# Optimization experiments

Measured on AMD Instinct MI355X. Metric: run time of the kernel, lower is better.

## Reference

```python
import math
import jax, jax.numpy as jnp
from jax import lax
import numpy as np

D_MODEL = 1024
BATCH = 32
SEQ = 256
DEPTH = 4
DEC_BATCH = 4
DEC_SEQ = 2048
PAST_LEN = 512

GRID_W = 64
NA_HEADS = 8
NA_DH = 64
NA_ROWS = 8
NA_COLS = 16
NA_QCOL_BLOCK = 16
NA_KCOL_BLOCK = 32
DIFF_HEADS = 4
DIFF_DH = 64
RET_HEADS = 8
RET_DH = 64
RET_CHUNK = 128
LRU_WIDTH = 512
LRU_BLOCKS = 8
LRU_CONV = 4
LRU_C = 8.0
N_BRANCH = 4
BRANCH_W = 512
D_FF = 4 * D_MODEL
ROPE_BASE = 10000.0
QUERY_BLOCK = 128
EPS = 1e-6
NEG_INF = -1e30

NA_W = NA_HEADS * NA_DH
DIFF_QK_W = 2 * DIFF_HEADS * DIFF_DH
DIFF_V_W = DIFF_HEADS * 2 * DIFF_DH
RET_W = RET_HEADS * RET_DH
IN_WIDTHS = (NA_W, NA_W, NA_W, DIFF_QK_W, DIFF_QK_W, DIFF_V_W, RET_W, RET_W, RET_W, RET_W, LRU_WIDTH, LRU_WIDTH, N_BRANCH * D_MODEL)
IN_WIDTH = sum(IN_WIDTHS)


def rmsnorm(x, g):
    xf = x.astype(jnp.float32)
    y = xf * lax.rsqrt(jnp.mean(jnp.square(xf), axis=-1, keepdims=True) + EPS)
    return (y * g.astype(jnp.float32)).astype(x.dtype)


def modulation(cond, ada_w, ada_b):
    m = jax.nn.silu(cond) @ ada_w + ada_b
    return [part[:, None, :] for part in jnp.split(m, 6, axis=-1)]


def split_cols(z):
    outs = []
    start = 0
    for w in IN_WIDTHS:
        outs.append(z[..., start:start + w])
        start += w
    return outs


def split_heads(z, n_heads):
    b, t, _ = z.shape
    return z.reshape(b, t, n_heads, -1).transpose(0, 2, 1, 3)


def merge_heads(z):
    b, h, t, d = z.shape
    return z.transpose(0, 2, 1, 3).reshape(b, t, h * d)


def diff_qk_heads(z):
    b, t, _ = z.shape
    return z.reshape(b, t, 2, DIFF_HEADS, DIFF_DH).transpose(0, 2, 3, 1, 4)


def axial_angles(n, dim):
    t = jnp.arange(n)
    quarter = dim // 4
    inv = ROPE_BASE ** (-jnp.arange(quarter, dtype=jnp.float32) / quarter)
    ang_r = (t // GRID_W).astype(jnp.float32)[:, None] * inv
    ang_c = (t % GRID_W).astype(jnp.float32)[:, None] * inv
    return ang_r, ang_c


def rotate(x, ang):
    x1, x2 = jnp.split(x, 2, axis=-1)
    cos = jnp.cos(ang).astype(x.dtype)
    sin = jnp.sin(ang).astype(x.dtype)
    return jnp.concatenate([x1 * cos - x2 * sin, x2 * cos + x1 * sin], axis=-1)


def axial_rope(x, ang_r, ang_c):
    xr, xc = jnp.split(x, 2, axis=-1)
    return jnp.concatenate([rotate(xr, ang_r), rotate(xc, ang_c)], axis=-1)


def dense_attention(q, k, v):
    b, h, nq, d = q.shape
    nb = nq // QUERY_BLOCK
    scale = d ** -0.5
    qb = q.reshape(b, h, nb, QUERY_BLOCK, d).transpose(2, 0, 1, 3, 4)

    def one_block(qi):
        s = jnp.einsum('bhqd,bhkd->bhqk', qi, k).astype(jnp.float32) * scale
        p = jax.nn.softmax(s, axis=-1).astype(v.dtype)
        return jnp.einsum('bhqk,bhkd->bhqd', p, v)

    o = lax.map(one_block, qb)
    return o.transpose(1, 2, 0, 3, 4).reshape(b, h, nq, d)


def diff_attention(q, k, v, lam):
    b, _, h, nq, d = q.shape
    nb = nq // QUERY_BLOCK
    scale = d ** -0.5
    qb = q.reshape(b, 2, h, nb, QUERY_BLOCK, d).transpose(3, 0, 1, 2, 4, 5)

    def one_block(qi):
        s = jnp.einsum('bchqd,bchkd->bchqk', qi, k).astype(jnp.float32) * scale
        p = jax.nn.softmax(s, axis=-1)
        a = (p[:, 0] - lam * p[:, 1]).astype(v.dtype)
        return jnp.einsum('bhqk,bhkd->bhqd', a, v)

    o = lax.map(one_block, qb)
    return o.transpose(1, 2, 0, 3, 4).reshape(b, h, nq, v.shape[-1])


def neighbourhood_attention(q, k, v, k_ctx, v_ctx, rpb):
    b, h, n, d = q.shape
    rows = n // GRID_W
    kr = min(NA_ROWS, rows)
    ncb = GRID_W // NA_QCOL_BLOCK
    nloc = kr * NA_KCOL_BLOCK
    scale = d ** -0.5
    qcol = np.arange(GRID_W).reshape(ncb, NA_QCOL_BLOCK)
    kc0 = np.clip(np.arange(ncb) * NA_QCOL_BLOCK - NA_COLS // 2, 0, GRID_W - NA_KCOL_BLOCK)
    kcol = kc0[:, None] + np.arange(NA_KCOL_BLOCK)[None, :]
    cstart = np.clip(qcol - NA_COLS // 2, 0, GRID_W - NA_COLS)
    col_ok = jnp.asarray((kcol[:, None, :] >= cstart[:, :, None]) & (kcol[:, None, :] < cstart[:, :, None] + NA_COLS))
    dc_idx = np.clip(kcol[:, None, :] - qcol[:, :, None] + NA_COLS - 1, 0, 2 * NA_COLS - 2)
    bias_cols = rpb[:, :, dc_idx]
    kg = k.reshape(b, h, rows, GRID_W, d)
    vg = v.reshape(b, h, rows, GRID_W, d)
    qg = q.reshape(b, h, rows, ncb, NA_QCOL_BLOCK, d).transpose(2, 0, 1, 3, 4, 5)

    def one_row(args):
        r, qr = args
        rs = jnp.clip(r - kr // 2, 0, rows - kr)
        k_win = lax.dynamic_slice_in_dim(kg, rs, kr, axis=2)[:, :, :, kcol].transpose(0, 1, 3, 2, 4, 5)
        v_win = lax.dynamic_slice_in_dim(vg, rs, kr, axis=2)[:, :, :, kcol].transpose(0, 1, 3, 2, 4, 5)
        dr = rs + jnp.arange(kr) - r + NA_ROWS - 1
        bias = bias_cols[:, dr].transpose(0, 2, 3, 1, 4).astype(jnp.float32)
        s_loc = jnp.einsum('bhjqd,bhjikd->bhjqik', qr, k_win).astype(jnp.float32) * scale + bias
        s_loc = jnp.where(col_ok[:, :, None, :], s_loc, NEG_INF)
        s_ctx = jnp.einsum('bhjqd,bhpd->bhjqp', qr, k_ctx).astype(jnp.float32) * scale
        s = jnp.concatenate([s_loc.reshape(b, h, ncb, NA_QCOL_BLOCK, nloc), s_ctx], axis=-1)
        p = jax.nn.softmax(s, axis=-1).astype(v.dtype)
        o_loc = jnp.einsum('bhjqn,bhjnd->bhjqd', p[..., :nloc], v_win.reshape(b, h, ncb, nloc, d))
        o_ctx = jnp.einsum('bhjqp,bhpd->bhjqd', p[..., nloc:], v_ctx)
        return o_loc + o_ctx

    o = lax.map(one_row, (jnp.arange(rows), qg))
    return o.transpose(1, 2, 0, 3, 4, 5).reshape(b, h, n, d)


def retention_chunkwise(q, k, v, log_g, s0, include_diag):
    b, h, t, _ = q.shape
    dv = v.shape[-1]
    nc = t // RET_CHUNK
    f32 = jnp.float32
    pos = jnp.arange(RET_CHUNK, dtype=f32)
    rel = pos[:, None] - pos[None, :]
    mask = rel >= 0 if include_diag else rel > 0
    lg = log_g.astype(f32)
    dmat = jnp.where(mask, jnp.exp(jnp.where(mask, rel, 0.0) * lg[:, None, None]), 0.0)
    xi = jnp.exp((pos + 1.0) * lg[:, None])[..., None]
    zeta = jnp.exp((RET_CHUNK - 1.0 - pos) * lg[:, None])[..., None]
    g_chunk = jnp.exp(RET_CHUNK * lg)[:, None, None]

    def chunks(z):
        return z.astype(f32).reshape(b, h, nc, RET_CHUNK, -1).transpose(2, 0, 1, 3, 4)

    def step(s, qkv):
        qc, kc, vc = qkv
        inner = jnp.einsum('bhnd,bhmd->bhnm', qc, kc) * dmat
        o = jnp.einsum('bhnm,bhme->bhne', inner, vc) + jnp.einsum('bhnd,bhde->bhne', qc, s) * xi
        s = g_chunk * s + jnp.einsum('bhmd,bhme->bhde', kc * zeta, vc)
        return s, o

    s_fin, o = lax.scan(step, s0.astype(f32), (chunks(q), chunks(k), chunks(v)))
    return o.transpose(1, 2, 0, 3, 4).reshape(b, h, t, dv), s_fin


def retention_bidir(q, k, v, lg_f, lg_b, s_f0, s_b0):
    o_f, s_f = retention_chunkwise(q, k, v, lg_f, s_f0, True)
    o_b, s_b = retention_chunkwise(q[:, :, ::-1], k[:, :, ::-1], v[:, :, ::-1], lg_b, s_b0, False)
    return o_f + o_b[:, :, ::-1], s_f, s_b


def centred_dwconv(x, w, bias):
    ch = x.shape[-1]
    y = lax.conv_general_dilated(x, w[:, None, :].astype(x.dtype), window_strides=(1,),
                                 padding=[((LRU_CONV - 1) // 2, LRU_CONV // 2)],
                                 dimension_numbers=('NWC', 'WIO', 'NWC'), feature_group_count=ch)
    return y + bias


def rglru_gates(x, wa, ba, wx, bx, lam):
    b, t, w = x.shape
    xf = x.astype(jnp.float32)
    xb = xf.reshape(b, t, LRU_BLOCKS, -1)
    r = jax.nn.sigmoid(jnp.einsum('btnd,nde->btne', xb, wa.astype(jnp.float32)).reshape(b, t, w) + ba.astype(jnp.float32))
    i = jax.nn.sigmoid(jnp.einsum('btnd,nde->btne', xb, wx.astype(jnp.float32)).reshape(b, t, w) + bx.astype(jnp.float32))
    log_a = -LRU_C * r * jax.nn.softplus(-lam.astype(jnp.float32))
    a = jnp.exp(log_a)
    u = jnp.sqrt(-jnp.expm1(2.0 * log_a)) * (i * xf)
    return a, u


def linear_scan(a, u, h0):
    u = u.at[:, 0].add(a[:, 0] * h0.astype(jnp.float32))

    def combine(left, right):
        a_l, u_l = left
        a_r, u_r = right
        return a_l * a_r, a_r * u_l + u_r

    _, hs = lax.associative_scan(combine, (a, u), axis=1)
    return hs


def rglru_bidir(x, p_fwd, p_bwd, h_f0, h_b0):
    a, u = rglru_gates(x, *p_fwd)
    h_f = linear_scan(a, u, h_f0)
    a, u = rglru_gates(x[:, ::-1], *p_bwd)
    h_b = linear_scan(a, u, h_b0)
    return h_f + h_b[:, ::-1], h_f[:, -1], h_b[:, -1]


def merge_branches(ys, gate_logits, w_branch, w_out):
    y = jnp.stack(ys, axis=-2)
    proj = jnp.einsum('btkw,kwd->btkd', y, w_branch)
    g = jax.nn.sigmoid(gate_logits.reshape(gate_logits.shape[:-1] + (N_BRANCH, D_MODEL)))
    return jnp.sum(g * proj, axis=-2) @ w_out


# ... rest of the reference not shown
```

## Files before the change

kernel.hip:

```cpp
#include <hip/hip_runtime.h>
#include <hip/hip_cooperative_groups.h>
#include <cstdio>
namespace cg = cooperative_groups;

#ifndef ONE_LAUNCH
#define ONE_LAUNCH 1
#endif

typedef unsigned short bf16_t;
using bf16x8 = __attribute__((ext_vector_type(8))) short;
using bf16x4 = __attribute__((ext_vector_type(4))) short;
using f32x4 = __attribute__((ext_vector_type(4))) float;
using u32x4 = __attribute__((ext_vector_type(4))) unsigned;
#define DI __device__ __forceinline__
#define MFMA16(a, b, c) __builtin_amdgcn_mfma_f32_16x16x32_bf16((a), (b), (c), 0, 0, 0)

struct P {
  const float* in[44];
  float* out;
  char* ws;
};

constexpr int D = 1024, NCTX = 8192;
constexpr int ZLD = 4160;
// ... 940 lines not shown
    for (int i = 0; i < 2; ++i) {
      rk1[i] = *(const u32x4*)(K1g + (size_t)(sr + i * 32) * ldk + sc);
      rk2[i] = *(const u32x4*)(K2g + (size_t)(sr + i * 32) * ldk + sc);
    }
#pragma unroll
    for (int i = 0; i < 4; ++i) rv[i] = *(const u32x4*)(Vg + (size_t)(sr + i * 32) * ldv + sc);
  };
  auto sstore = [&](int buf) __attribute__((always_inline)) {
    bf16_t* sb = smem + buf * STAGE_EL;
#pragma unroll
    for (int i = 0; i < 2; ++i) {
      *(u32x4*)(sb + (sr + i * 32) * LDT + sc) = rk1[i];
      *(u32x4*)(sb + (64 + sr + i * 32) * LDT + sc) = rk2[i];
    }
#pragma unroll
    for (int i = 0; i < 4; ++i) *(u32x4*)(sb + (128 + sr + i * 32) * LDT + sc) = rv[i];
  };
  const int last = ntiles - 1;
  gload(0);
  sstore(0);
  __syncthreads();
  for (int j = 0; j < ntiles; ++j) {
    gload(j + 1 < last ? j + 1 : last);
    asm volatile("" ::: "memory");
    {
      const bf16_t* sb = smem + (j & 1) * STAGE_EL;
      const bf16_t* sV = sb + 128 * LDT;
      f32x4 S1[4], S2[4];
      qk_scores(q1, sb, S1, fr, fq);
      qk_scores(q2, sb + 64 * LDT, S2, fr, fq);
      scale_scores(S1);
      scale_scores(S2);
      bf16x8 pb1[2], pb2[2];
      softmax_only(S1, O1, m1, l1, pb1);
      softmax_only(S2, O2, m2, l2, pb2);
      __builtin_amdgcn_s_setprio(1);
#pragma unroll
      for (int dt = 0; dt < 8; ++dt) {
#pragma unroll
        for (int s2 = 0; s2 < 2; ++s2) {
          const bf16_t* base = sV + (dt * 16 + fr) * LDT + 32 * s2 + 4 * fq;
          bf16x4 lo = *(const bf16x4*)base;
          bf16x4 hi = *(const bf16x4*)(base + 16);
          bf16x8 a = __builtin_shufflevector(lo, hi, 0, 1, 2, 3, 4, 5, 6, 7);
          O1[dt] = MFMA16(a, pb1[s2], O1[dt]);
          O2[dt] = MFMA16(a, pb2[s2], O2[dt]);
        }
      }
      __builtin_amdgcn_s_setprio(0);
    }
    __builtin_amdgcn_sched_barrier(0);
    sstore((j + 1) & 1);
    __syncthreads();
  }
}


DI void dense_item(const P& p, int b, int h, int qb, char* smem) {
  const int tid = otid(), lane = tid & 63, wid = tid >> 6, fr = lane & 15, fq = lane >> 4;
  const bf16_t* Z = (const bf16_t*)(p.ws + WS_Z);
  const bf16_t* VT = (const bf16_t*)(p.ws + WS_VTNA) + (size_t)(b * 512 + h * 64) * 256;
  bf16_t* Y4 = (bf16_t*)(p.ws + WS_Y4);
  const int rowbase = b * 256;
  const int qrow = rowbase + qb * 64 + wid * 16 + fr;
  bf16x8 qf[2];
#pragma unroll
  for (int ks = 0; ks < 2; ++ks) qf[ks] = *(const bf16x8*)(Z + (size_t)qrow * ZLD + ZC_NAQ + h * 64 + ks * 32 + fq * 8);
  f32x4 O[4];
#pragma unroll
  for (int dt = 0; dt < 4; ++dt) O[dt] = f32x4{0.f, 0.f, 0.f, 0.f};
  float m = -1e30f, lsum = 0.f;
  const bf16_t* Kb = Z + (size_t)rowbase * ZLD + ZC_NAK + h * 64;
  attn_loop<64, true, 2>(4,
      [&](int j, const bf16_t*& Kg, int& ldk, const bf16_t*& Vg, int& ldv) __attribute__((always_inline)) { Kg = Kb + (size_t)j * 64 * ZLD; ldk = ZLD; Vg = VT + j * 64; ldv = 256; },
      [&](int, f32x4 (&S)[4]) __attribute__((always_inline)) { scale_scores(S); }, qf, O, m, lsum, (bf16_t*)smem, tid);
  const float lt = xsum32(xsum16(lsum));
  const float inv = 1.f / lt;
#pragma unroll
  for (int dt = 0; dt < 4; ++dt)
    *(bf16x4*)(Y4 + (size_t)qrow * 2048 + h * 64 + dt * 16 + fq * 4) = pack4(O[dt][0] * inv, O[dt][1] * inv, O[dt][2] * inv, O[dt][3] * inv);
}

DI void na_item(const P& p, int l, int b, int h, int r, char* smem) {
  float* srpb = (float*)(smem + 73728);
  const int tid = otid(), lane = tid & 63, wid = tid >> 6, fr = lane & 15, fq = lane >> 4;
  const bf16_t* Z = (const bf16_t*)(p.ws + WS_Z);
  const bf16_t* VT = (const bf16_t*)(p.ws + WS_VTNA) + VT_LAT + (size_t)(b * 512 + h * 64) * 2048;
  const bf16_t* CK = (const bf16_t*)(p.ws + WS_CKNA) + (size_t)(b * 8 + h) * 32768;
  const bf16_t* CVT = (const bf16_t*)(p.ws + WS_CVNA) + (size_t)(b * 8 + h) * 32768;
  bf16_t* Y4 = (bf16_t*)(p.ws + WS_Y4);
  for (int i = tid; i < 465; i += 256) srpb[i] = p.in[19][(size_t)(l * 8 + h) * 465 + i];
  const int rowbase = NCTX + b * 2048;
  const int qcol = wid * 16 + fr;
  const int qrow = rowbase + r * 64 + qcol;
  bf16x8 qf[2];
#pragma unroll
  for (int ks = 0; ks < 2; ++ks) qf[ks] = *(const bf16x8*)(Z + (size_t)qrow * ZLD + ZC_NAQ + h * 64 + ks * 32 + fq * 8);
  f32x4 O[4];
#pragma unroll
  for (int dt = 0; dt < 4; ++dt) O[dt] = f32x4{0.f, 0.f, 0.f, 0.f};
  float m = -1e30f, lsum = 0.f;
  int rs = r - 4;
  rs = rs < 0 ? 0 : (rs > 24 ? 24 : rs);
  int cstart = qcol - 8;
  cstart = cstart < 0 ? 0 : (cstart > 48 ? 48 : cstart);
  const bf16_t* Kb = Z + (size_t)rowbase * ZLD + ZC_NAK + h * 64;
  attn_loop<64, true, 2>(16,
      [&](int j, const bf16_t*& Kg, int& ldk, const bf16_t*& Vg, int& ldv) __attribute__((always_inline)) {
        if (j < 8) { Kg = Kb + (size_t)(rs + j) * 64 * ZLD; ldk = ZLD; Vg = VT + (rs + j) * 64; ldv = 2048; }
        else { Kg = CK + (size_t)(j - 8) * 64 * 64; ldk = 64; Vg = CVT + (j - 8) * 64; ldv = 512; }
      },
      [&](int j, f32x4 (&S)[4]) __attribute__((always_inline)) {
        if (j < 8) {
          const int dr = rs + j - r + 7;
#pragma unroll
          for (int s = 0; s < 4; ++s)
#pragma unroll
            for (int i = 0; i < 4; ++i) {
              int kcol = s * 16 + fq * 4 + i;
              bool ok = (kcol >= cstart) && (kcol < cstart + 16);
              int dc = kcol - qcol + 15;
              dc = dc < 0 ? 0 : (dc > 30 ? 30 : dc);
              float bias = srpb[dr * 31 + dc];
              S[s][i] = ok ? (S[s][i] * 0.18033688f + bias * 1.44269504f) : -1e30f;
            }
        } else {
          scale_scores(S);
        }
      },
      qf, O, m, lsum, (bf16_t*)smem, tid);
  const float lt = xsum32(xsum16(lsum));
  const float inv = 1.f / lt;
#pragma unroll
  for (int dt = 0; dt < 4; ++dt)
    *(bf16x4*)(Y4 + (size_t)qrow * 2048 + h * 64 + dt * 16 + fq * 4) = pack4(O[dt][0] * inv, O[dt][1] * inv, O[dt][2] * inv, O[dt][3] * inv);
}

DI void diff_item(const P& p, int l, bool latent, int b, int h, int qb, char* smem) {
  const int tid = otid(), lane = tid & 63, wid = tid >> 6, fr = lane & 15, fq = lane >> 4;
  const bf16_t* Z = (const bf16_t*)(p.ws + WS_Z);
  const int T = latent ? 2048 : 256;
  const int rowbase = latent ? NCTX + b * 2048 : b * 256;
  const bf16_t* VT = (const bf16_t*)(p.ws + WS_VTDF) + (latent ? (size_t)VT_LAT + (size_t)(b * 512 + h * 128) * 2048 : (size_t)(b * 512 + h * 128) * 256);
  const bf16_t* CVT = (const bf16_t*)(p.ws + WS_CVDF) + (size_t)(b * 4 + h) * 65536;
  bf16_t* Y4 = (bf16_t*)(p.ws + WS_Y4);
  const int qrow = rowbase + qb * 64 + wid * 16 + fr;
  float d1 = p.in[20][l * 64 + lane] * p.in[21][l * 64 + lane];
  float d2 = p.in[22][l * 64 + lane] * p.in[23][l * 64 + lane];
  d1 = wave_sum(d1);
  d2 = wave_sum(d2);
  const float lam_init = 0.8f - 0.6f * expf(-0.3f * (float)l);
  const float lam = expf(d1) - expf(d2) + lam_init;
  const int nown = T >> 6;
  const int ntiles = nown + (latent ? 8 : 0);

  f32x4 O1[8];
  f32x4 O[8];
  {
    bf16x8 q1[2], q2[2];
#pragma unroll
    for (int ks = 0; ks < 2; ++ks) {
      q1[ks] = *(const bf16x8*)(Z + (size_t)qrow * ZLD + ZC_DFQ + h * 64 + ks * 32 + fq * 8);
      q2[ks] = *(const bf16x8*)(Z + (size_t)qrow * ZLD + ZC_DFQ + 256 + h * 64 + ks * 32 + fq * 8);
    }
#pragma unroll
    for (int dt = 0; dt < 8; ++dt) { O1[dt] = f32x4{0.f, 0.f, 0.f, 0.f}; O[dt] = f32x4{0.f, 0.f, 0.f, 0.f}; }
    float m1 = -1e30f, l1 = 0.f, m2 = -1e30f, l2 = 0.f;
    const bf16_t* Kb = Z + (size_t)rowbase * ZLD + ZC_DFK + h * 64;
    const bf16_t* CK = (const bf16_t*)(p.ws + WS_CKDF) + (size_t)((b * 2) * 4 + h) * 32768;
    diff_loop(ntiles,
        [&](int j, const bf16_t*& K1g, const bf16_t*& K2g, int& ldk, const bf16_t*& Vg, int& ldv) __attribute__((always_inline)) {
          if (j < nown) { K1g = Kb + (size_t)j * 64 * ZLD; K2g = K1g + 256; ldk = ZLD; Vg = VT + j * 64; ldv = T; }
          else { K1g = CK + (size_t)(j - nown) * 64 * 64; K2g = K1g + 4 * 32768; ldk = 64; Vg = CVT + (j - nown) * 64; ldv = 512; }
        },
        q1, q2, O1, O, m1, l1, m2, l2, (bf16_t*)smem, tid);
    const float inv1 = 1.f / xsum32(xsum16(l1));
    const float inv2 = lam / xsum32(xsum16(l2));
#pragma unroll
    for (int dt = 0; dt < 8; ++dt) {
      O[dt][0] = O1[dt][0] * inv1 - O[dt][0] * inv2;
      O[dt][1] = O1[dt][1] * inv1 - O[dt][1] * inv2;
      O[dt][2] = O1[dt][2] * inv1 - O[dt][2] * inv2;
      O[dt][3] = O1[dt][3] * inv1 - O[dt][3] * inv2;
    }
  }
  float ss = 0.f;
#pragma unroll
  for (int dt = 0; dt < 8; ++dt) ss += O[dt][0] * O[dt][0] + O[dt][1] * O[dt][1] + O[dt][2] * O[dt][2] + O[dt][3] * O[dt][3];
  ss = xsum32(xsum16(ss));
  const float rsn = rsqrtf(ss * (1.f / 128.f) + 1e-6f) * (1.f - lam_init);
  const float* gn = p.in[24] + l * 128;
#pragma unroll
  for (int dt = 0; dt < 8; ++dt) {
    int dv = dt * 16 + fq * 4;
    float4 g = *(const float4*)(gn + dv);
    *(bf16x4*)(Y4 + (size_t)qrow * 2048 + 512 + h * 128 + dv) = pack4(O[dt][0] * rsn * g.x, O[dt][1] * rsn * g.y, O[dt][2] * rsn * g.z, O[dt][3] * rsn * g.w);
  }
}

DI void ret_item(const P& p, int l, bool latent, int b, int h, int qb, char* smem) {
  bf16_t* sV0 = (bf16_t*)smem + 64 * LDT;
  const int tid = otid(), lane = tid & 63, wid = tid >> 6, fr = lane & 15, fq = lane >> 4;
  const bf16_t* Z = (const bf16_t*)(p.ws + WS_Z);
  const int T = latent ? 2048 : 256;
  const int rowbase = latent ? NCTX + b * 2048 : b * 256;
  const bf16_t* VT = (const bf16_t*)(p.ws + WS_VTRT) + (latent ? (size_t)VT_LAT + (size_t)(b * 512 + h * 64) * 2048 : (size_t)(b * 512 + h * 64) * 256);
  bf16_t* Y4 = (bf16_t*)(p.ws + WS_Y4);
  const int tq = qb * 64 + wid * 16 + fr;
  const int qrow = rowbase + tq;
  const float lgf = log1pf(-expf(p.in[25][l * 8 + h]));
  const float lgb = log1pf(-expf(p.in[26][l * 8 + h]));
  bf16x8 qf[2];
#pragma unroll
  for (int ks = 0; ks < 2; ++ks) qf[ks] = *(const bf16x8*)(Z + (size_t)qrow * ZLD + ZC_RTQ + h * 64 + ks * 32 + fq * 8);
  f32x4 O[4];
#pragma unroll
  for (int dt = 0; dt < 4; ++dt) O[dt] = f32x4{0.f, 0.f, 0.f, 0.f};
  float mdummy = 0.f, ldummy = 0.f;
  const int dq = wid * 16 + fr;
  float AF[4], BF[4], AB[4], BB[4];
#pragma unroll
  for (int u = 0; u < 4; ++u) {
    AF[u] = __expf(-lgf * (float)(u * 16));
    AB[u] = __expf(lgb * (float)(u * 16));
    BF[u] = __expf(-lgf * (float)(fq * 4 + u));
    BB[u] = __expf(lgb * (float)(fq * 4 + u));
  }
  const bf16_t* Kb = Z + (size_t)rowbase * ZLD + ZC_RTK + h * 64;
  attn_loop<64, false, 2>(T >> 6,
      [&](int j, const bf16_t*& Kg, int& ldk, const bf16_t*& Vg, int& ldv) __attribute__((always_inline)) { Kg = Kb + (size_t)j * 64 * ZLD; ldk = ZLD; Vg = VT + j * 64; ldv = T; },
      [&](int j, f32x4 (&S)[4]) __attribute__((always_inline)) {
        if (j == qb) {
#pragma unroll
          for (int s = 0; s < 4; ++s)
#pragma unroll
            for (int i = 0; i < 4; ++i) {
              int tk = j * 64 + s * 16 + fq * 4 + i;
              int dd = tq - tk;
              float w = dd >= 0 ? __expf(lgf * (float)dd) : __expf(lgb * (float)(-dd));
              S[s][i] *= w;
            }
        } else if (j < qb) {
          const float qfac = __expf(lgf * (float)((qb - j) * 64 + dq));
#pragma unroll
          for (int s = 0; s < 4; ++s) {
            const float f = qfac * AF[s];
            S[s][0] *= f * BF[0]; S[s][1] *= f * BF[1]; S[s][2] *= f * BF[2]; S[s][3] *= f * BF[3];
          }
        } else {
          const float qfac = __expf(lgb * (float)((j - qb) * 64 - dq));
#pragma unroll
          for (int s = 0; s < 4; ++s) {
            const float f = qfac * AB[s];
            S[s][0] *= f * BB[0]; S[s][1] *= f * BB[1]; S[s][2] *= f * BB[2]; S[s][3] *= f * BB[3];
          }
        }
      },
      qf, O, mdummy, ldummy, (bf16_t*)smem, tid);
  if (latent) {
    for (int dir = 0; dir < 2; ++dir) {
      const float* S0 = (dir == 0 ? p.in[6] : p.in[7]) + ((size_t)((b * 4 + l) * 8 + h)) * 4096;
#pragma unroll
      for (int i = 0; i < 4; ++i) {
        int e = (tid + i * 256) * 4;
        float4 v = *(const float4*)(S0 + e);
        int dk = e >> 6, dv = e & 63;
        sV0[(dv + 0) * LDT + dk] = f2bf(v.x);
        sV0[(dv + 1) * LDT + dk] = f2bf(v.y);
        sV0[(dv + 2) * LDT + dk] = f2bf(v.z);
        sV0[(dv + 3) * LDT + dk] = f2bf(v.w);
      }
      __syncthreads();
      const float sc = dir == 0 ? __expf(lgf * (float)(tq + 1)) : __expf(lgb * (float)(T - tq));
      bf16x8 pb[2];
#pragma unroll
      for (int s2 = 0; s2 < 2; ++s2) {
        const bf16_t* qp = Z + (size_t)qrow * ZLD + ZC_RTQ + h * 64 + 32 * s2 + 4 * fq;
        bf16x4 lo = *(const bf16x4*)qp;
        bf16x4 hi = *(const bf16x4*)(qp + 16);
        f32x4 flo = {bfs2f(lo[0]) * sc, bfs2f(lo[1]) * sc, bfs2f(lo[2]) * sc, bfs2f(lo[3]) * sc};
        f32x4 fhi = {bfs2f(hi[0]) * sc, bfs2f(hi[1]) * sc, bfs2f(hi[2]) * sc, bfs2f(hi[3]) * sc};
        pb[s2] = pack8(flo, fhi);
      }
      pv_step<64>(pb, sV0, O, fr, fq);
      __syncthreads();
    }
  }
  float ss = 0.f;
#pragma unroll
  for (int dt = 0; dt < 4; ++dt) ss += O[dt][0] * O[dt][0] + O[dt][1] * O[dt][1] + O[dt][2] * O[dt][2] + O[dt][3] * O[dt][3];
  ss = xsum32(xsum16(ss));
  const float rsn = rsqrtf(ss * (1.f / 64.f) + 1e-6f);
  const float* gn = p.in[27] + l * 512 + h * 64;
#pragma unroll
  for (int dt = 0; dt < 4; ++dt) {
    int dv = dt * 16 + fq * 4;
    float4 g = *(const float4*)(gn + dv);
    bf16x4 sg = *(const bf16x4*)(Z + (size_t)qrow * ZLD + ZC_RTG + h * 64 + dv);
    *(bf16x4*)(Y4 + (size_t)qrow * 2048 + 1024 + h * 64 + dv) =
        pack4(O[dt][0] * rsn * g.x * bfs2f(sg[0]), O[dt][1] * rsn * g.y * bfs2f(sg[1]), O[dt][2] * rsn * g.z * bfs2f(sg[2]), O[dt][3] * rsn * g.w * bfs2f(sg[3]));
  }
}

DI void ret_state_item(const P& p, int l, int b, int h) {
  const int tid_ = otid(), lane = tid_ & 63, wid = tid_ >> 6, fr = lane & 15, fq = lane >> 4;
  const bf16_t* KT = (const bf16_t*)(p.ws + WS_KTRT) + (size_t)(b * 512 + h * 64) * 256;
  const bf16_t* VT = (const bf16_t*)(p.ws + WS_VTRT) + (size_t)(b * 512 + h * 64) * 256;
  const float lgf = log1pf(-expf(p.in[25][l * 8 + h]));
  const float lgb = log1pf(-expf(p.in[26][l * 8 + h]));
  f32x4 af[4], ab[4];
#pragma unroll
  for (int nt = 0; nt < 4; ++nt) { af[nt] = f32x4{0.f, 0.f, 0.f, 0.f}; ab[nt] = f32x4{0.f, 0.f, 0.f, 0.f}; }
  for (int ks = 0; ks < 8; ++ks) {
    const int t0 = ks * 32 + fq * 8;
    bf16x8 kraw = *(const bf16x8*)(KT + (size_t)(wid * 16 + fr) * 256 + t0);
    bf16x8 kf, kb;
#pragma unroll
    for (int j = 0; j < 8; ++j) {
      float kv = bfs2f(kraw[j]);
      int t = t0 + j;
      kf[j] = (short)f2bf(kv * __expf(lgf * (float)(255 - t)));
      kb[j] = (short)f2bf(kv * __expf(lgb * (float)t));
    }
#pragma unroll
    for (int nt = 0; nt < 4; ++nt) {
      bf16x8 vb = *(const bf16x8*)(VT + (size_t)(nt * 16 + fr) * 256 + t0);
      af[nt] = MFMA16(kf, vb, af[nt]);
      ab[nt] = MFMA16(kb, vb, ab[nt]);
    }
  }
  float* of = p.out + O_RF + ((size_t)((b * 4 + l) * 8 + h)) * 4096;
  float* ob = p.out + O_RB + ((size_t)((b * 4 + l) * 8 + h)) * 4096;
#pragma unroll
  for (int nt = 0; nt < 4; ++nt)
#pragma unroll
    for (int i = 0; i < 4; ++i) {
      int dk = wid * 16 + fq * 4 + i, dv = nt * 16 + fr;
      of[dk * 64 + dv] = af[nt][i];
      ob[dk * 64 + dv] = ab[nt][i];
    }
}

DI void lru_gates_item(const P& p, int l, int chunk, int n, char* smem) {
  float* XDf = (float*)smem;
  bf16_t* XDb = (bf16_t*)(XDf + 4096);
  const int tid = otid(), lane = tid & 63, wid = tid >> 6, fr = lane & 15, fq = lane >> 4;
  const int row0 = chunk * 64;
  const bool latent = row0 >= NCTX;
  const int T = latent ? 2048 : 256;
  const int tseq0 = latent ? ((row0 - NCTX) & 2047) : (row0 & 255);
  const bf16_t* Z = (const bf16_t*)(p.ws + WS_Z);
  const bf16_t* WL = (const bf16_t*)(p.ws + WS_WLRU);
  bf16_t* LA = (bf16_t*)(p.ws + WS_LA);
  bf16_t* LU = (bf16_t*)(p.ws + WS_LU);
  const int ch0 = n * 64;
  {
    const float cw0 = p.in[28][(l * 4 + 0) * 512 + ch0 + lane];
    const float cw1 = p.in[28][(l * 4 + 1) * 512 + ch0 + lane];
    const float cw2 = p.in[28][(l * 4 + 2) * 512 + ch0 + lane];
    const float cw3 = p.in[28][(l * 4 + 3) * 512 + ch0 + lane];
    const float cb = p.in[29][l * 512 + ch0 + lane];
    const bf16_t* xcol = Z + (size_t)row0 * ZLD + ZC_LRX + ch0 + lane;
    const int t0 = wid * 16;
    auto ld = [&](int tl) -> float {
      int ts = tseq0 + tl;
      return (ts < 0 || ts >= T) ? 0.f : bf2f(xcol[(ptrdiff_t)tl * ZLD]);
    };
    float xm1 = ld(t0 - 1), x0 = ld(t0), x1 = ld(t0 + 1);
#pragma unroll
    for (int i = 0; i < 16; ++i) {
      float x2 = ld(t0 + i + 2);
      float xd = cw0 * xm1 + cw1 * x0 + cw2 * x1 + cw3 * x2 + cb;
      XDf[(t0 + i) * 64 + lane] = xd;
      XDb[(t0 + i) * LDT + lane] = f2bf(xd);
      xm1 = x0; x0 = x1; x1 = x2;
    }
  }
  __syncthreads();
  bf16x8 af[2];
#pragma unroll
  for (int ks = 0; ks < 2; ++ks) af[ks] = *(const bf16x8*)(XDb + (wid * 16 + fr) * LDT + ks * 32 + fq * 8);
#pragma unroll 1
  for (int dir = 0; dir < 2; ++dir) {
    const float* bav = (dir == 0 ? p.in[31] : p.in[36]) + l * 512 + ch0;
    const float* bxv = (dir == 0 ? p.in[33] : p.in[38]) + l * 512 + ch0;
    const float* lamv = (dir == 0 ? p.in[34] : p.in[39]) + l * 512 + ch0;
#pragma unroll
    for (int et = 0; et < 4; ++et) {
      f32x4 da = {0.f, 0.f, 0.f, 0.f}, dx = {0.f, 0.f, 0.f, 0.f};
#pragma unroll
      for (int ks = 0; ks < 2; ++ks) {
        bf16x8 wa = *(const bf16x8*)(WL + (size_t)((dir * 2 + 0) * 8 + n) * 4096 + (et * 16 + fr) * 64 + ks * 32 + fq * 8);
        bf16x8 wx = *(const bf16x8*)(WL + (size_t)((dir * 2 + 1) * 8 + n) * 4096 + (et * 16 + fr) * 64 + ks * 32 + fq * 8);
        da = MFMA16(af[ks], wa, da);
        dx = MFMA16(af[ks], wx, dx);
      }
      const int e = et * 16 + fr;
      const float ba_ = bav[e], bx_ = bxv[e];
      const float sp = log1pf(expf(-lamv[e]));
      float lav[4], uv[4];
#pragma unroll
      for (int i = 0; i < 4; ++i) {
        int tl = wid * 16 + fq * 4 + i;
        float rg = sigmoidf_(da[i] + ba_);
        float ig = sigmoidf_(dx[i] + bx_);
        float la = -8.f * rg * sp;
        lav[i] = la;
        uv[i] = sqrtf(1.f - __expf(2.f * la)) * (ig * XDf[tl * 64 + e]);
      }
      const size_t idx = (size_t)dir * 8388608 + ((size_t)chunk * 512 + ch0 + e) * 64 + wid * 16 + fq * 4;
      *(bf16x4*)(LA + idx) = pack4(lav[0], lav[1], lav[2], lav[3]);
      *(bf16x4*)(LU + idx) = pack4(uv[0], uv[1], uv[2], uv[3]);
    }
  }
  __syncthreads();
}

DI void lru_scan_witem(const P& p, int l, int bglob, int g, int lane) {
  const bool latent = bglob >= 32;
  const int T = latent ? 2048 : 256;
  const int rowbase = latent ? NCTX + (bglob - 32) * 2048 : bglob * 256;
  const int chunk0 = rowbase >> 6, nch = T >> 6;
  const int ch = g * 64 + lane;
  const bf16_t* LA = (const bf16_t*)(p.ws + WS_LA);
  const bf16_t* LU = (const bf16_t*)(p.ws + WS_LU);
  bf16_t* HF = (bf16_t*)(p.ws + WS_HF);
  const bf16_t* LG = (const bf16_t*)(p.ws + WS_LG);
  bf16_t* Y4 = (bf16_t*)(p.ws + WS_Y4);
  {
    float h = latent ? p.in[8][((bglob - 32) * 4 + l) * 512 + ch] : 0.f;
    bf16x8 ca[8], cu[8], na[8], nu[8];
    {
      const size_t b0 = ((size_t)chunk0 * 512 + ch) * 64;
#pragma unroll
      for (int q = 0; q < 8; ++q) { ca[q] = *(const bf16x8*)(LA + b0 + q * 8); cu[q] = *(const bf16x8*)(LU + b0 + q * 8); }
    }
    for (int cc = 0; cc < nch; ++cc) {
      const size_t cbase = ((size_t)(chunk0 + cc) * 512 + ch) * 64;
      const int cn = (cc + 1 < nch) ? cc + 1 : cc;
      const size_t nb = ((size_t)(chunk0 + cn) * 512 + ch) * 64;
#pragma unroll
      for (int q = 0; q < 8; ++q) { na[q] = *(const bf16x8*)(LA + nb + q * 8); nu[q] = *(const bf16x8*)(LU + nb + q * 8); }
#pragma unroll
      for (int q = 0; q < 8; ++q) {
        bf16x8 ho;
#pragma unroll
        for (int j = 0; j < 8; ++j) {
          float a = __expf(bfs2f(ca[q][j]));
          h = a * h + bfs2f(cu[q][j]);
          ho[j] = (short)f2bf(h);
        }
        *(bf16x8*)(HF + cbase + q * 8) = ho;
      }
#pragma unroll
      for (int q = 0; q < 8; ++q) { ca[q] = na[q]; cu[q] = nu[q]; }
    }
    if (!latent) p.out[O_LF + (size_t)(bglob * 4 + l) * 512 + ch] = h;
  }
  {
    float h = latent ? p.in[9][((bglob - 32) * 4 + l) * 512 + ch] : 0.f;
    const bf16_t* LAb = LA + 8388608;
    const bf16_t* LUb = LU + 8388608;
    bf16x8 ca[4], cu[4], chf[4], cg_[4], na[4], nu[4], nhf[4], ng[4];
    const int nb_ = 2 * nch;
    {
      const size_t b0 = ((size_t)(chunk0 + nch - 1) * 512 + ch) * 64 + 32;
#pragma unroll
      for (int q = 0; q < 4; ++q) {
        ca[q] = *(const bf16x8*)(LAb + b0 + q * 8); cu[q] = *(const bf16x8*)(LUb + b0 + q * 8);
        chf[q] = *(const bf16x8*)(HF + b0 + q * 8); cg_[q] = *(const bf16x8*)(LG + b0 + q * 8);
      }
    }
    for (int bi = 0; bi < nb_; ++bi) {
      const int chunk = nch - 1 - (bi >> 1), half = 1 - (bi & 1);
      const int bn = (bi + 1 < nb_) ? bi + 1 : bi;
      const int chunkn = nch - 1 - (bn >> 1), halfn = 1 - (bn & 1);
      const size_t nb = ((size_t)(chunk0 + chunkn) * 512 + ch) * 64 + halfn * 32;
#pragma unroll
      for (int q = 0; q < 4; ++q) {
        na[q] = *(const bf16x8*)(LAb + nb + q * 8); nu[q] = *(const bf16x8*)(LUb + nb + q * 8);
        nhf[q] = *(const bf16x8*)(HF + nb + q * 8); ng[q] = *(const bf16x8*)(LG + nb + q * 8);
      }
      bf16_t* yrow = Y4 + (size_t)(rowbase + chunk * 64 + half * 32) * 2048 + 1536 + ch;
#pragma unroll
      for (int q = 3; q >= 0; --q) {
#pragma unroll
        for (int j = 7; j >= 0; --j) {
          float a = __expf(bfs2f(ca[q][j]));
          h = a * h + bfs2f(cu[q][j]);
          float y = (bfs2f(chf[q][j]) + h) * bfs2f(cg_[q][j]);
          yrow[(size_t)(q * 8 + j) * 2048] = f2bf(y);
        }
      }
#pragma unroll
      for (int q = 0; q < 4; ++q) { ca[q] = na[q]; cu[q] = nu[q]; chf[q] = nhf[q]; cg_[q] = ng[q]; }
    }
    if (!latent) p.out[O_LB + (size_t)(bglob * 4 + l) * 512 + ch] = h;
  }
}

DI int next_item(unsigned* ctr, int* s_item) {
  __syncthreads();
  if (threadIdx.x == 0) *s_item = (int)atomicAdd(ctr, 1u);
  __syncthreads();
  return *s_item;
}
DI void phase_mixa(const P& p, int l, char* smem, int* s_item) {
  unsigned* ctr = (unsigned*)(p.ws + WS_BAR + 14336) + l * 2;
  const int NGRAB = 512 + 512;
  for (;;) {
    int q = next_item(ctr, s_item);
    if (q >= NGRAB) break;
    if (q < 512) { diff_item(p, l, true, q >> 7, (q >> 5) & 3, q & 31, smem); continue; }
    q -= 512;
#pragma unroll 1
    for (int u = 0; u < 4; ++u) { const int g = q * 4 + u; lru_gates_item(p, l, g >> 3, g & 7, smem); }
  }
}
DI void phase_mixb(const P& p, int l, char* smem, int* s_item) {
  unsigned* ctr = (unsigned*)(p.ws + WS_BAR + 14336) + l * 2 + 1;
  const int NGRAB = 72 + 1024 + 1024 + 256 + 256 + 256 + 32;
  for (;;) {
    int q = next_item(ctr, s_item);
    if (q >= NGRAB) break;
    if (q < 72) {
      const int tid = otid(), lane = tid & 63, wid = tid >> 6;
      int bglob, g;
      if (q < 32) {
        if (wid == 0) { bglob = 32 + (q >> 3); g = q & 7; }
        else { int ci = q * 3 + wid - 1; bglob = ci >> 3; g = ci & 7; }
      } else {
        int ci = 96 + (q - 32) * 4 + wid;
        bglob = ci >> 3; g = ci & 7;
      }
      lru_scan_witem(p, l, bglob, g, lane);
      continue;
    }
    q -= 72;
    if (q < 1024) { ret_item(p, l, true, q >> 8, (q >> 5) & 7, q & 31, smem); continue; }
    q -= 1024;
    if (q < 1024) { na_item(p, l, q >> 8, (q >> 5) & 7, q & 31, smem); continue; }
    q -= 1024;
    if (q < 256) {
#pragma unroll 1
      for (int u = 0; u < 2; ++u) { const int g = q * 2 + u; diff_item(p, l, false, g >> 4, (g >> 2) & 3, g & 3, smem); }
      continue;
    }
    q -= 256;
    if (q < 256) {
#pragma unroll 1
      for (int u = 0; u < 4; ++u) { const int g = q * 4 + u; dense_item(p, g >> 5, (g >> 2) & 7, g & 3, smem); }
      continue;
    }
    q -= 256;
    if (q < 256) {
#pragma unroll 1
      for (int u = 0; u < 4; ++u) { const int g = q * 4 + u; ret_item(p, l, false, g >> 5, (g >> 2) & 7, g & 3, smem); }
      continue;
    }
    q -= 256;
#pragma unroll 1
    for (int u = 0; u < 8; ++u) { const int g = q * 8 + u; ret_state_item(p, l, g >> 3, g & 7); }
  }
}

#define XB_TMO 128
#define XB_XCNT(j) (256 + 64 * (j))
#define XB_XSUB(j) (1280 + 64 * (j))
#define XB_XGEN(j) (2304 + 64 * (j))
#define XB_TOP 3328
#define XB_TOPGEN 3392
#define XCD_BAR_WORDS 3456
#define XB_SPIN_CAP (1u << 18)
#define LAS __attribute__((address_space(3)))
DI unsigned xb_ld(unsigned* p) { return __hip_atomic_load(p, __ATOMIC_RELAXED, __HIP_MEMORY_SCOPE_AGENT); }
DI unsigned xb_add(unsigned* p, unsigned v) { return __hip_atomic_fetch_add(p, v, __ATOMIC_RELAXED, __HIP_MEMORY_SCOPE_AGENT); }
DI unsigned xb_xcc_id() { return (unsigned)__builtin_amdgcn_s_getreg((3 << 11) | 20) & 0xFu; }
#define XB_SPIN(cond, bar) do { unsigned _sp = 0; while (cond) { __builtin_amdgcn_s_sleep(1); \
    if ((++_sp & 255u) == 0u) { if (xb_ld(&(bar)[XB_TMO])) break; if (_sp > XB_SPIN_CAP) { atomicAdd(&(bar)[XB_TMO], 1u); break; } } } } while (0)
struct XcdBarrier { unsigned* bar; unsigned x; volatile LAS unsigned* st; };
DI XcdBarrier xcd_barrier_post(unsigned* bar, volatile LAS unsigned* st) {
  XcdBarrier b; b.bar = bar; b.x = xb_xcc_id(); b.st = st;
  if (threadIdx.x == 0) (void)xb_add(&bar[XB_XCNT(b.x)], 1u);
  return b;
}
DI void xcd_barrier_complete(unsigned* bar, unsigned x, unsigned& nloc, unsigned& nx) {
  const unsigned G = gridDim.x * gridDim.y * gridDim.z;
  unsigned sum, cnt, mine, sp = 0u;
  for (;;) {
    sum = 0u; cnt = 0u; mine = 0u;
#pragma unroll
    for (unsigned j = 0; j < 16; ++j) { const unsigned c = xb_ld(&bar[XB_XCNT(j)]); sum += c; cnt += (c > 0u) ? 1u : 0u; mine = (j == x) ? c : mine; }
    if (sum == G) break;
    __builtin_amdgcn_s_sleep(1);
    if ((++sp & 255u) == 0u) { if (xb_ld(&bar[XB_TMO])) break; if (sp > XB_SPIN_CAP) { atomicAdd(&bar[XB_TMO], 1u); break; } }
  }
  nloc = mine > 0u ? mine : 1u; nx = cnt > 0u ? cnt : 1u;
}
DI void xcd_barrier(const XcdBarrier& b) {
  asm volatile("s_waitcnt vmcnt(0)" ::: "memory");
  __syncthreads();
  if (threadIdx.x == 0) {
    unsigned* bar = b.bar;
    __builtin_amdgcn_s_waitcnt(0);
    unsigned nloc = b.st[0], nx = b.st[1];
    if (nloc == 0u) { xcd_barrier_complete(bar, b.x, nloc, nx); b.st[0] = nloc; b.st[1] = nx; }
    const unsigned old = xb_add(&bar[XB_XSUB(b.x)], 1u);
    const unsigned gen = old / nloc;
    if (old + 1u == (gen + 1u) * nloc) {
      __builtin_amdgcn_fence(__ATOMIC_RELEASE, "agent");
      asm volatile("s_waitcnt vmcnt(0)" ::: "memory");
      const unsigned og = xb_add(&bar[XB_TOP], 1u);
      const unsigned tg = og / nx;
      if (og + 1u == (tg + 1u) * nx) xb_add(&bar[XB_TOPGEN], 1u);
      else XB_SPIN(xb_ld(&bar[XB_TOPGEN]) == tg, bar);
      __builtin_amdgcn_fence(__ATOMIC_ACQUIRE, "agent");
      xb_add(&bar[XB_XGEN(b.x)], 1u);
      asm volatile("s_waitcnt vmcnt(0)" ::: "memory");
    } else {
      XB_SPIN(xb_ld(&bar[XB_XGEN(b.x)]) == gen, bar);
      __builtin_amdgcn_fence(__ATOMIC_ACQUIRE, "agent");
      asm volatile("s_waitcnt vmcnt(0)" ::: "memory");
    }
  }
  __syncthreads();
}

enum { PH_INIT = 0, PH_PRE0, PH_GIN, PH_MIXA, PH_MIXB, PH_MERGE, PH_OUT, PH_POSTMIX, PH_FF1, PH_FF2, PH_POSTFFN };

DI void run_phase(const P& p, int ph, int l, char* smem, int* s_item) {
  switch (ph) {
    case PH_INIT:
      phase_mod(p, smem);
      phase_convert(p, 0, smem);
      break;
    case PH_PRE0: phase_row(p, 0, 0); break;
    case PH_GIN: phase_gin(p, l, smem); break;
    case PH_MIXA: phase_mixa(p, l, smem, s_item); break;
    case PH_MIXB: phase_mixb(p, l, smem, s_item); break;
    case PH_MERGE: phase_merge(p, smem); break;
    case PH_OUT:
      phase_gemm_plain<0>((const bf16_t*)(p.ws + WS_H), 1024, (const bf16_t*)(p.ws + WS_WOUT), 1024, (bf16_t*)(p.ws + WS_Y), smem);
      break;
    case PH_POSTMIX: phase_row(p, l, 1); break;
    case PH_FF1:
      phase_gemm_plain<1>((const bf16_t*)(p.ws + WS_H), 1024, (const bf16_t*)(p.ws + WS_W1), 4096, (bf16_t*)(p.ws + WS_U), smem);
      break;
    case PH_FF2:
      phase_gemm_plain<0>((const bf16_t*)(p.ws + WS_U), 4096, (const bf16_t*)(p.ws + WS_W2), 1024, (bf16_t*)(p.ws + WS_Y), smem);
      break;
    case PH_POSTFFN:
      phase_row(p, l, 2);
      if (l < 3) phase_convert(p, l + 1, smem);
      break;
    default: break;
  }
}

DI void decode_step(int step, int& ph, int& l) {
  if (step < 2) { ph = step; l = 0; }
  else { int s = step - 2; l = s / 9; ph = PH_GIN + (s % 9); }
}
constexpr int NSTEPS = 38;

__global__ void __launch_bounds__(256, 2) hybrid_flow_mega(P p) {
  __shared__ __attribute__((aligned(16))) char smem[SMEM_BYTES];
  __shared__ uint4 xb_words;
  __shared__ int s_item;
  cg::grid_group grid = cg::this_grid();
  if (threadIdx.x == 0) xb_words = make_uint4(0u, 0u, 0u, 0u);
  __syncthreads();
  XcdBarrier xb = xcd_barrier_post((unsigned*)(p.ws + WS_BAR), (volatile LAS unsigned*)&xb_words);
  for (int step = 0; step < NSTEPS; ++step) {
    int ph, l;
    decode_step(step, ph, l);
#ifdef PROBE_DUP
    const int reps = (ph == PROBE_DUP) ? 2 : 1;
    for (int rep = 0; rep < reps; ++rep)
#endif
    run_phase(p, ph, l, smem, &s_item);
#ifdef PROBE_CONV
    if (ph == PH_POSTFFN && l < 3) phase_convert(p, l + 1, smem);
#endif
    if (p.ws == nullptr) grid.sync();
    if (step + 1 < NSTEPS) xcd_barrier(xb);
#ifdef PROBE_SYNC
    if (step + 1 < NSTEPS) xcd_barrier(xb);
#endif
  }
}

#if !ONE_LAUNCH
__global__ void __launch_bounds__(256, 2) hybrid_flow_phase(P p, int ph, int l) {
  __shared__ __attribute__((aligned(16))) char smem[SMEM_BYTES];
  __shared__ int s_item;
  run_phase(p, ph, l, smem, &s_item);
}
#endif

extern "C" void kernel_launch(void* const* d_in, const int* in_sizes, int n_in, void* d_out, int out_size, void* d_ws,
                              size_t ws_size, hipStream_t stream) {
  (void)in_sizes; (void)n_in; (void)out_size; (void)ws_size;
  P p{};
  for (int i = 0; i < 44; ++i) p.in[i] = (const float*)d_in[i];
  p.out = (float*)d_out;
  p.ws = (char*)d_ws;
#if ONE_LAUNCH
  static int grid_blocks = 0;
  if (!grid_blocks) {
    int dev = 0, cus = 0, per_cu = 0;
    hipGetDevice(&dev);
    hipDeviceGetAttribute(&cus, hipDeviceAttributeMultiprocessorCount, dev);
    hipOccupancyMaxActiveBlocksPerMultiprocessor(&per_cu, hybrid_flow_mega, 256, 0);
    if (per_cu < 1) per_cu = 1;
    if (per_cu > 2) per_cu = 2;
    grid_blocks = cus * per_cu;
  }
  (void)hipMemsetAsync((char*)d_ws + WS_BAR, 0, 16384, stream);
  void* args[] = {&p};
  hipError_t e = hipLaunchCooperativeKernel((void*)hybrid_flow_mega, dim3(grid_blocks), dim3(256), args, 0, stream);
  if (e != hipSuccess) fprintf(stderr, "cooperative launch failed: %s (grid %d)\n", hipGetErrorString(e), grid_blocks);
#else
  const int grid_blocks = 512;
  for (int step = 0; step < NSTEPS; ++step) {
    int ph, l;
    if (step < 2) { ph = step; l = 0; }
    else { int s = step - 2; l = s / 9; ph = PH_GIN + (s % 9); }
    hipLaunchKernelGGL(hybrid_flow_phase, dim3(grid_blocks), dim3(256), 0, stream, p, ph, l);
  }
#endif
}
```

Before: 7.143 ms.

## Process two query blocks per retention work item to share K/V tile loads

Adds ret_item2, which computes two 64-row query blocks per work item against each staged K/V tile. It double-buffers the tiles through LDS with register prefetch and reuses the V fragments for both blocks' MFMAs. Decay factors are factorised into precomputed per-lane terms. The latent and context retention item counts are halved to match, which cuts K/V global and LDS traffic but leaves fewer, heavier work items for load balancing and raises register pressure.

```diff
diff --git a/kernel.hip b/kernel.hip
--- a/kernel.hip
+++ b/kernel.hip
@@ -1266,6 +1266,178 @@
   }
 }
 
+DI void ret_decay(f32x4 (&S)[4], int j, int qbk, int tq, int dq, int fq, float lgf, float lgb, const float (&AF)[4], const float (&BF)[4],
+                  const float (&AB)[4], const float (&BB)[4]) {
+  if (j == qbk) {
+#pragma unroll
+    for (int s = 0; s < 4; ++s)
+#pragma unroll
+      for (int i = 0; i < 4; ++i) {
+        int tk = j * 64 + s * 16 + fq * 4 + i;
+        int dd = tq - tk;
+        float w = dd >= 0 ? __expf(lgf * (float)dd) : __expf(lgb * (float)(-dd));
+        S[s][i] *= w;
+      }
+  } else if (j < qbk) {
+    const float qfac = __expf(lgf * (float)((qbk - j) * 64 + dq));
+#pragma unroll
+    for (int s = 0; s < 4; ++s) {
+      const float f = qfac * AF[s];
+      S[s][0] *= f * BF[0]; S[s][1] *= f * BF[1]; S[s][2] *= f * BF[2]; S[s][3] *= f * BF[3];
+    }
+  } else {
+    const float qfac = __expf(lgb * (float)((j - qbk) * 64 - dq));
+#pragma unroll
+    for (int s = 0; s < 4; ++s) {
+      const float f = qfac * AB[s];
+      S[s][0] *= f * BB[0]; S[s][1] *= f * BB[1]; S[s][2] *= f * BB[2]; S[s][3] *= f * BB[3];
+    }
+  }
+}
+DI void ret_item2(const P& p, int l, bool latent, int b, int h, int qp, char* smem_) {
+  bf16_t* smem = (bf16_t*)smem_;
+  constexpr int STAGE_EL = 128 * LDT;
+  bf16_t* sV0 = smem + 64 * LDT;
+  const int tid = otid(), lane = tid & 63, wid = tid >> 6, fr = lane & 15, fq = lane >> 4;
+  const bf16_t* Z = (const bf16_t*)(p.ws + WS_Z);
+  const int T = latent ? 2048 : 256;
+  const int rowbase = latent ? NCTX + b * 2048 : b * 256;
+  const bf16_t* VT = (const bf16_t*)(p.ws + WS_VTRT) + (latent ? (size_t)VT_LAT + (size_t)(b * 512 + h * 64) * 2048 : (size_t)(b * 512 + h * 64) * 256);
+  bf16_t* Y4 = (bf16_t*)(p.ws + WS_Y4);
+  const int qbA = 2 * qp, qbB = 2 * qp + 1;
+  const int dq = wid * 16 + fr;
+  const int tqA = qbA * 64 + dq, tqB = tqA + 64;
+  const int qrowA = rowbase + tqA, qrowB = qrowA + 64;
+  const float lgf = log1pf(-expf(p.in[25][l * 8 + h]));
+  const float lgb = log1pf(-expf(p.in[26][l * 8 + h]));
+  bf16x8 qA[2], qB[2];
+#pragma unroll
+  for (int ks = 0; ks < 2; ++ks) {
+    qA[ks] = *(const bf16x8*)(Z + (size_t)qrowA * ZLD + ZC_RTQ + h * 64 + ks * 32 + fq * 8);
+    qB[ks] = *(const bf16x8*)(Z + (size_t)qrowB * ZLD + ZC_RTQ + h * 64 + ks * 32 + fq * 8);
+  }
+  f32x4 OA[4], OB[4];
+#pragma unroll
+  for (int dt = 0; dt < 4; ++dt) { OA[dt] = f32x4{0.f, 0.f, 0.f, 0.f}; OB[dt] = f32x4{0.f, 0.f, 0.f, 0.f}; }
+  float AF[4], BF[4], AB[4], BB[4];
+#pragma unroll
+  for (int u = 0; u < 4; ++u) {
+    AF[u] = __expf(-lgf * (float)(u * 16));
+    AB[u] = __expf(lgb * (float)(u * 16));
+    BF[u] = __expf(-lgf * (float)(fq * 4 + u));
+    BB[u] = __expf(lgb * (float)(fq * 4 + u));
+  }
+  const bf16_t* Kb = Z + (size_t)rowbase * ZLD + ZC_RTK + h * 64;
+  u32x4 rk[2], rv[2];
+  const int sr = tid >> 3, sc = (tid & 7) * 8;
+  auto gload = [&](int j) __attribute__((always_inline)) {
+#pragma unroll
+    for (int i = 0; i < 2; ++i) {
+      rk[i] = *(const u32x4*)(Kb + ((size_t)j * 64 + sr + i * 32) * ZLD + sc);
+      rv[i] = *(const u32x4*)(VT + (size_t)(sr + i * 32) * T + j * 64 + sc);
+    }
+  };
+  auto sstore = [&](int buf) __attribute__((always_inline)) {
+    bf16_t* sb = smem + buf * STAGE_EL;
+#pragma unroll
+    for (int i = 0; i < 2; ++i) {
+      *(u32x4*)(sb + (sr + i * 32) * LDT + sc) = rk[i];
+      *(u32x4*)(sb + (64 + sr + i * 32) * LDT + sc) = rv[i];
+    }
+  };
+  const int ntiles = T >> 6, last = ntiles - 1;
+  gload(0);
+  sstore(0);
+  __syncthreads();
+  for (int j = 0; j < ntiles; ++j) {
+    gload(j + 1 < last ? j + 1 : last);
+    asm volatile("" ::: "memory");
+    {
+      const bf16_t* sK = smem + (j & 1) * STAGE_EL;
+      const bf16_t* sV = sK + 64 * LDT;
+      f32x4 SA[4], SB[4];
+      qk_scores(qA, sK, SA, fr, fq);
+      qk_scores(qB, sK, SB, fr, fq);
+      ret_decay(SA, j, qbA, tqA, dq, fq, lgf, lgb, AF, BF, AB, BB);
+      ret_decay(SB, j, qbB, tqB, dq, fq, lgf, lgb, AF, BF, AB, BB);
+      bf16x8 pA[2], pB[2];
+      pA[0] = pack8(SA[0], SA[1]); pA[1] = pack8(SA[2], SA[3]);
+      pB[0] = pack8(SB[0], SB[1]); pB[1] = pack8(SB[2], SB[3]);
+      __builtin_amdgcn_s_setprio(1);
+#pragma unroll
+      for (int dt = 0; dt < 4; ++dt) {
+#pragma unroll
+        for (int s2 = 0; s2 < 2; ++s2) {
+          const bf16_t* base = sV + (dt * 16 + fr) * LDT + 32 * s2 + 4 * fq;
+          bf16x4 lo = *(const bf16x4*)base;
+          bf16x4 hi = *(const bf16x4*)(base + 16);
+          bf16x8 a = __builtin_shufflevector(lo, hi, 0, 1, 2, 3, 4, 5, 6, 7);
+          OA[dt] = MFMA16(a, pA[s2], OA[dt]);
+          OB[dt] = MFMA16(a, pB[s2], OB[dt]);
+        }
+      }
+      __builtin_amdgcn_s_setprio(0);
+    }
+    __builtin_amdgcn_sched_barrier(0);
+    sstore((j + 1) & 1);
+    __syncthreads();
+  }
+  if (latent) {
+    for (int dir = 0; dir < 2; ++dir) {
+      const float* S0 = (dir == 0 ? p.in[6] : p.in[7]) + ((size_t)((b * 4 + l) * 8 + h)) * 4096;
+#pragma unroll
+      for (int i = 0; i < 4; ++i) {
+        int e = (tid + i * 256) * 4;
+        float4 v = *(const float4*)(S0 + e);
+        int dk = e >> 6, dv = e & 63;
+        sV0[(dv + 0) * LDT + dk] = f2bf(v.x);
+        sV0[(dv + 1) * LDT + dk] = f2bf(v.y);
+        sV0[(dv + 2) * LDT + dk] = f2bf(v.z);
+        sV0[(dv + 3) * LDT + dk] = f2bf(v.w);
+      }
+      __syncthreads();
+#pragma unroll
+      for (int blk = 0; blk < 2; ++blk) {
+        const int tq = blk == 0 ? tqA : tqB;
+        const int qrow = blk == 0 ? qrowA : qrowB;
+        const float scl = dir == 0 ? __expf(lgf * (float)(tq + 1)) : __expf(lgb * (float)(T - tq));
+        bf16x8 pb[2];
+#pragma unroll
+        for (int s2 = 0; s2 < 2; ++s2) {
+          const bf16_t* qp_ = Z + (size_t)qrow * ZLD + ZC_RTQ + h * 64 + 32 * s2 + 4 * fq;
+          bf16x4 lo = *(const bf16x4*)qp_;
+          bf16x4 hi = *(const bf16x4*)(qp_ + 16);
+          f32x4 flo = {bfs2f(lo[0]) * scl, bfs2f(lo[1]) * scl, bfs2f(lo[2]) * scl, bfs2f(lo[3]) * scl};
+          f32x4 fhi = {bfs2f(hi[0]) * scl, bfs2f(hi[1]) * scl, bfs2f(hi[2]) * scl, bfs2f(hi[3]) * scl};
+          pb[s2] = pack8(flo, fhi);
+        }
+        if (blk == 0) pv_step<64>(pb, sV0, OA, fr, fq);
+        else pv_step<64>(pb, sV0, OB, fr, fq);
+      }
+      __syncthreads();
+    }
+  }
+  const float* gn = p.in[27] + l * 512 + h * 64;
+#pragma unroll
+  for (int blk = 0; blk < 2; ++blk) {
+    f32x4 (&O)[4] = blk == 0 ? OA : OB;
+    const int qrow = blk == 0 ? qrowA : qrowB;
+    float ss = 0.f;
+#pragma unroll
+    for (int dt = 0; dt < 4; ++dt) ss += O[dt][0] * O[dt][0] + O[dt][1] * O[dt][1] + O[dt][2] * O[dt][2] + O[dt][3] * O[dt][3];
+    ss = xsum32(xsum16(ss));
+    const float rsn = rsqrtf(ss * (1.f / 64.f) + 1e-6f);
+#pragma unroll
+    for (int dt = 0; dt < 4; ++dt) {
+      int dv = dt * 16 + fq * 4;
+      float4 g = *(const float4*)(gn + dv);
+      bf16x4 sg = *(const bf16x4*)(Z + (size_t)qrow * ZLD + ZC_RTG + h * 64 + dv);
+      *(bf16x4*)(Y4 + (size_t)qrow * 2048 + 1024 + h * 64 + dv) =
+          pack4(O[dt][0] * rsn * g.x * bfs2f(sg[0]), O[dt][1] * rsn * g.y * bfs2f(sg[1]), O[dt][2] * rsn * g.z * bfs2f(sg[2]), O[dt][3] * rsn * g.w * bfs2f(sg[3]));
+    }
+  }
+}
+
 DI void ret_state_item(const P& p, int l, int b, int h) {
   const int tid_ = otid(), lane = tid_ & 63, wid = tid_ >> 6, fr = lane & 15, fq = lane >> 4;
   const bf16_t* KT = (const bf16_t*)(p.ws + WS_KTRT) + (size_t)(b * 512 + h * 64) * 256;
@@ -1483,7 +1655,7 @@
 }
 DI void phase_mixb(const P& p, int l, char* smem, int* s_item) {
   unsigned* ctr = (unsigned*)(p.ws + WS_BAR + 14336) + l * 2 + 1;
-  const int NGRAB = 72 + 1024 + 1024 + 256 + 256 + 256 + 32;
+  const int NGRAB = 72 + 512 + 1024 + 256 + 256 + 256 + 32;
   for (;;) {
     int q = next_item(ctr, s_item);
     if (q >= NGRAB) break;
@@ -1501,8 +1673,8 @@
       continue;
     }
     q -= 72;
-    if (q < 1024) { ret_item(p, l, true, q >> 8, (q >> 5) & 7, q & 31, smem); continue; }
-    q -= 1024;
+    if (q < 512) { ret_item2(p, l, true, q >> 7, (q >> 4) & 7, q & 15, smem); continue; }
+    q -= 512;
     if (q < 1024) { na_item(p, l, q >> 8, (q >> 5) & 7, q & 31, smem); continue; }
     q -= 1024;
     if (q < 256) {
@@ -1519,7 +1691,7 @@
     q -= 256;
     if (q < 256) {
 #pragma unroll 1
-      for (int u = 0; u < 4; ++u) { const int g = q * 4 + u; ret_item(p, l, false, g >> 5, (g >> 2) & 7, g & 3, smem); }
+      for (int u = 0; u < 2; ++u) { const int g = q * 2 + u; ret_item2(p, l, false, g >> 4, (g >> 1) & 7, g & 1, smem); }
       continue;
     }
     q -= 256;
```

Result: no change. 7.092 ms (-0.7%).
